# Performance work log

Hardware: AMD Instinct MI355X
Metric: run time of the kernel (lower is better)

## Reference

```python
import math
import jax, jax.numpy as jnp
from jax import lax

D_MODEL = 2048
BATCH = 8
SEQ = 2048
DEPTH = 4

GRID_W = 64
CTX_LEN = 256
N_MIXERS = 2
N_FOURIER_LAYERS = (DEPTH + 1) // 2
N_SSD_LAYERS = DEPTH // 2
FOURIER_GROUPS = 8
SSD_EXPAND = 2
SSD_D_INNER = SSD_EXPAND * D_MODEL
SSD_HEAD_DIM = 64
SSD_HEADS = SSD_D_INNER // SSD_HEAD_DIM
SSD_GROUPS = 8
SSD_STATE = 128
SSD_CONV = 3
SSD_CHUNK = 128
SSD_GN = SSD_GROUPS * SSD_STATE
SSD_STATE_COLS = SSD_D_INNER + SSD_GN + 2 * SSD_HEADS
SSD_IN_DIM = SSD_STATE_COLS + SSD_GN + SSD_D_INNER
SSD_CONV_DIM = SSD_D_INNER + 2 * SSD_GN
D_FF = 5632
FFN_CONV = 3
EPS = 1e-6
MOD_SCALE = 0.5
DT_MIN = 1e-3
DT_MAX = 1e-1
A_MIN = 1.0
A_MAX = 16.0


def rmsnorm(x, g):
    xf = x.astype(jnp.float32)
    y = xf * lax.rsqrt(jnp.mean(xf * xf, axis=-1, keepdims=True) + EPS)
    return (y * g.astype(jnp.float32)).astype(x.dtype)


def modulate(h, shift, scale):
    return h * (1 + scale) + shift


def dwconv1d(u, w, b):
    K = w.shape[0]
    pad = K // 2
    L = u.shape[1]
    up = jnp.pad(u, ((0, 0), (pad, pad), (0, 0)))
    out = up[:, 0:L] * w[0]
    for k in range(1, K):
        out = out + up[:, k:k + L] * w[k]
    return out + b


def dwconv2d_grid(u, w, b):
    Bsz, L, C = u.shape
    rows = L // GRID_W
    kh, kw = w.shape[0], w.shape[1]
    g = jnp.pad(u.reshape(Bsz, rows, GRID_W, C), ((0, 0), (kh // 2, kh // 2), (kw // 2, kw // 2), (0, 0)))
    out = b
    for i in range(kh):
        for j in range(kw):
            out = out + g[:, i:i + rows, j:j + GRID_W] * w[i, j]
    return out.reshape(Bsz, L, C)


def fourier_mix(h, w):
    Bsz, L, D = h.shape
    hg = h.astype(jnp.float32).reshape(Bsz, L, FOURIER_GROUPS, D // FOURIER_GROUPS)
    f = jnp.fft.fft2(hg, axes=(1, 3), norm="ortho").real
    return f.reshape(Bsz, L, D).astype(h.dtype) @ w


def conv_ffn(h, w_up, w_down, conv_fn):
    gate, val = jnp.split(h @ w_up, 2, axis=-1)
    return (jax.nn.silu(conv_fn(gate)) * val) @ w_down


def ssd_chunked(xs, dt, a, bm, cm, h0, with_output):
    f32 = jnp.float32
    Bsz, L, H, P = xs.shape
    G, N = bm.shape[-2], bm.shape[-1]
    R = H // G
    nc = L // SSD_CHUNK
    dtc = dt.astype(f32).reshape(Bsz, nc, SSD_CHUNK, G, R)
    xdt = xs.astype(f32).reshape(Bsz, nc, SSD_CHUNK, G, R, P) * dtc[..., None]
    acs = jnp.cumsum(dtc * a.astype(f32).reshape(G, R), axis=2)
    bmc = bm.astype(f32).reshape(Bsz, nc, SSD_CHUNK, G, N)
    decay_to_end = jnp.exp(acs[:, :, -1:] - acs)
    states = jnp.einsum('bcsgn,bcsgr,bcsgrp->bcgrpn', bmc, decay_to_end, xdt)

    def step(h, inp):
        s, d = inp
        return h * jnp.exp(d)[..., None, None] + s, h

    h_init = h0.astype(f32).reshape(Bsz, G, R, P, N)
    final, h_in = lax.scan(step, h_init, (jnp.moveaxis(states, 1, 0), jnp.moveaxis(acs[:, :, -1], 1, 0)))
    final = final.reshape(Bsz, H, P, N)
    if not with_output:
        return None, final
    h_in = jnp.moveaxis(h_in, 0, 1)
    cmc = cm.astype(f32).reshape(Bsz, nc, SSD_CHUNK, G, N)
    acs_t = jnp.moveaxis(acs, 2, -1)
    seg = acs_t[..., :, None] - acs_t[..., None, :]
    lower = jnp.tril(jnp.ones((SSD_CHUNK, SSD_CHUNK), dtype=bool))
    decay = jnp.exp(jnp.where(lower, seg, -jnp.inf))
    scores = jnp.einsum('bclgn,bcsgn->bcgls', cmc, bmc)
    y_diag = jnp.einsum('bcgls,bcgrls,bcsgrp->bclgrp', scores, decay, xdt)
    y_off = jnp.einsum('bclgn,bcgrpn,bclgr->bclgrp', cmc, h_in, jnp.exp(acs))
    return (y_diag + y_off).reshape(Bsz, L, H, P), final


def ssd_branch_inputs(h, w_in, conv_w, conv_b, full):
    Bsz, L, _ = h.shape
    xb_dim = SSD_D_INNER + SSD_GN
    p = h @ (w_in if full else w_in[:, :SSD_STATE_COLS])
    xb = jax.nn.silu(dwconv1d(p[..., :xb_dim], conv_w[:, :xb_dim], conv_b[:xb_dim]))
    xs = xb[..., :SSD_D_INNER].reshape(Bsz, L, SSD_HEADS, SSD_HEAD_DIM)
    bm = xb[..., SSD_D_INNER:].reshape(Bsz, L, SSD_GROUPS, SSD_STATE)
    dt_raw = p[..., xb_dim:SSD_STATE_COLS].reshape(Bsz, L, 2, SSD_HEADS)
    if not full:
        return xs, bm, dt_raw, None, None
    cpre = p[..., SSD_STATE_COLS:SSD_STATE_COLS + SSD_GN]
    cm = jax.nn.silu(dwconv1d(cpre, conv_w[:, xb_dim:], conv_b[xb_dim:])).reshape(Bsz, L, SSD_GROUPS, SSD_STATE)
    z = p[..., SSD_STATE_COLS + SSD_GN:]
    return xs, bm, dt_raw, cm, z


def bidir_ssd(xs, bm, cm, dt_raw, dt_bias, a_log, d_skip, h0_fwd, h0_bwd, with_output):
    f32 = jnp.float32
    dt = jax.nn.softplus(dt_raw.astype(f32) + dt_bias.astype(f32))
    a = -jnp.exp(a_log.astype(f32))

    def rev(t):
        return None if t is None else jnp.flip(t, axis=1)

    y_f, h_f = ssd_chunked(xs, dt[:, :, 0], a[0], bm, cm, h0_fwd, with_output)
    y_b, h_b = ssd_chunked(rev(xs), rev(dt[:, :, 1]), a[1], rev(bm), rev(cm), h0_bwd, with_output)
    if not with_output:
        return None, h_f, h_b
    skip = (d_skip[0] + d_skip[1]).astype(f32)[:, None] * xs.astype(f32)
    return y_f + rev(y_b) + skip, h_f, h_b


def ssd_gated_out(y, z, norm_g, w_out):
    Bsz, L = y.shape[0], y.shape[1]
    g = y.reshape(Bsz, L, SSD_GROUPS, SSD_D_INNER // SSD_GROUPS) * jax.nn.silu(
        z.astype(jnp.float32)).reshape(Bsz, L, SSD_GROUPS, SSD_D_INNER // SSD_GROUPS)
    g = g * lax.rsqrt(jnp.mean(g * g, axis=-1, keepdims=True) + EPS)
    g = g.reshape(Bsz, L, SSD_D_INNER) * norm_g.astype(jnp.float32)
    return g.astype(z.dtype) @ w_out


def ssd_mixer(a_lat, a_ctx, w_in, conv_w, conv_b, dt_bias, a_log, d_skip, norm_g, w_out, ctx_out):
    Bsz = a_lat.shape[0]
    zeros = jnp.zeros((Bsz, SSD_HEADS, SSD_HEAD_DIM, SSD_STATE), jnp.float32)
    cx, cb, cdt, cc, cz = ssd_branch_inputs(a_ctx, w_in, conv_w, conv_b, ctx_out)
    y_ctx, h_f, h_b = bidir_ssd(cx, cb, cc, cdt, dt_bias, a_log, d_skip, zeros, zeros, ctx_out)
    lx, lb, ldt, lc, lz = ssd_branch_inputs(a_lat, w_in, conv_w, conv_b, True)
    y_lat, _, _ = bidir_ssd(lx, lb, lc, ldt, dt_bias, a_log, d_skip, h_f, h_b, True)
    out_lat = ssd_gated_out(y_lat, lz, norm_g, w_out)
    out_ctx = ssd_gated_out(y_ctx, cz, norm_g, w_out) if ctx_out else None
    return out_lat, out_ctx


def setup_inputs(seed: int = 0) -> dict:
    key = jax.random.key(seed)
    ks = jax.random.split(key, 24)
    f32 = jnp.float32
    n_a, n_b = N_FOURIER_LAYERS, N_SSD_LAYERS

    def dense(k, shape, fan_in, scale=1.0):
        return jax.random.normal(k, shape, f32) * (scale * fan_in ** -0.5)

    def gain(k, shape):
        return 1.0 + 0.05 * jax.random.normal(k, shape, f32)

    def small(k, shape):
        return 0.02 * jax.random.normal(k, shape, f32)

    dt = jnp.exp(jax.random.uniform(ks[13], (n_b, 2, SSD_HEADS), f32, math.log(DT_MIN), math.log(DT_MAX)))
    dt_bias = dt + jnp.log(-jnp.expm1(-dt))
    a_log = jnp.log(jax.random.uniform(ks[14], (n_b, 2, SSD_HEADS), f32, A_MIN, A_MAX))
    return {
        "x": jax.random.normal(ks[0], (BATCH, SEQ, D_MODEL), f32),
        "c": jax.random.normal(ks[1], (BATCH, D_MODEL), f32),
        "ctx": jax.random.normal(ks[2], (BATCH, CTX_LEN, D_MODEL), f32),
        "c_ctx": jax.random.normal(ks[3], (D_MODEL,), f32),
        "w_mod": dense(ks[4], (DEPTH, D_MODEL, 6 * D_MODEL), D_MODEL, MOD_SCALE),
        "b_mod": small(ks[5], (DEPTH, 6 * D_MODEL)),
        "norm_mix_g": gain(ks[6], (DEPTH, D_MODEL)),
        "norm_ffn_g": gain(ks[7], (DEPTH, D_MODEL)),
        "four_w": dense(ks[8], (n_a, D_MODEL, D_MODEL), D_MODEL),
        "ssd_w_in": dense(ks[9], (n_b, D_MODEL, SSD_IN_DIM), D_MODEL),
        "ssd_conv_w": dense(ks[10], (n_b, SSD_CONV, SSD_CONV_DIM), SSD_CONV),
        "ssd_conv_b": small(ks[11], (n_b, SSD_CONV_DIM)),
        "ssd_dt_bias": dt_bias,
        "ssd_a_log": a_log,
        "ssd_d": 1.0 + 0.1 * jax.random.normal(ks[12], (n_b, 2, SSD_HEADS), f32),
        "ssd_norm_g": gain(ks[15], (n_b, SSD_D_INNER)),
        "ssd_w_out": dense(ks[16], (n_b, SSD_D_INNER, D_MODEL), SSD_D_INNER),
        "ffn_w_up": dense(ks[17], (DEPTH, D_MODEL, 2 * D_FF), D_MODEL),
        "ffn_conv_w": dense(ks[18], (DEPTH, FFN_CONV, FFN_CONV, D_FF), FFN_CONV * FFN_CONV),
        "ffn_conv_b": small(ks[19], (DEPTH, D_FF)),
        "ffn_w_down": dense(ks[20], (DEPTH, D_FF, D_MODEL), D_FF),
        "final_g": gain(ks[21], (D_MODEL,)),
    }


def reference(x, c, ctx, c_ctx, w_mod, b_mod, norm_mix_g, norm_ffn_g, four_w, ssd_w_in, ssd_conv_w,
              ssd_conv_b, ssd_dt_bias, ssd_a_log, ssd_d, ssd_norm_g, ssd_w_out, ffn_w_up, ffn_conv_w,
              ffn_conv_b, ffn_w_down, final_g):
    s_lat = jax.nn.silu(c)
    s_ctx = jax.nn.silu(c_ctx)
    for i in range(DEPTH):
        last = i == DEPTH - 1
        is_ssd = (i % N_MIXERS) == 1
        j = i // N_MIXERS
        sh1, sc1, g1, sh2, sc2, g2 = jnp.split((s_lat @ w_mod[i] + b_mod[i])[:, None, :], 6, axis=-1)
        a_lat = modulate(rmsnorm(x, norm_mix_g[i]), sh1, sc1)
        if (not last) or is_ssd:
            n_cols = 2 * D_MODEL if last else 6 * D_MODEL
            m_ctx = jnp.split(s_ctx @ w_mod[i][:, :n_cols] + b_mod[i][:n_cols], n_cols // D_MODEL)
            a_ctx = modulate(rmsnorm(ctx, norm_mix_g[i]), m_ctx[0], m_ctx[1])
        if is_ssd:
            y_lat, y_ctx = ssd_mixer(a_lat, a_ctx, ssd_w_in[j], ssd_conv_w[j], ssd_conv_b[j], ssd_dt_bias[j],
                                     ssd_a_log[j], ssd_d[j], ssd_norm_g[j], ssd_w_out[j], not last)
        else:
            y_lat = fourier_mix(a_lat, four_w[j])
            y_ctx = None if last else fourier_mix(a_ctx, four_w[j])
        x = x + g1 * y_lat
        b_lat = modulate(rmsnorm(x, norm_ffn_g[i]), sh2, sc2)
        x = x + g2 * conv_ffn(b_lat, ffn_w_up[i], ffn_w_down[i],
                              lambda u: dwconv2d_grid(u, ffn_conv_w[i], ffn_conv_b[i]))
        if not last:
            ctx = ctx + m_ctx[2] * y_ctx
            b_ctx = modulate(rmsnorm(ctx, norm_ffn_g[i]), m_ctx[3], m_ctx[4])
            ctx = ctx + m_ctx[5] * conv_ffn(b_ctx, ffn_w_up[i], ffn_w_down[i],
                                            lambda u: dwconv1d(u, ffn_conv_w[i][FFN_CONV // 2], ffn_conv_b[i]))
    return rmsnorm(x, final_g)
```

## Files before the change

kernel.hip:

```cpp
#include <hip/hip_runtime.h>
#include <cstdio>
#include <cstdint>

#define LAS __attribute__((address_space(3)))
#define GAS __attribute__((address_space(1)))
typedef unsigned short bf16_t;
typedef short bf16x8 __attribute__((ext_vector_type(8)));
typedef float f32x4 __attribute__((ext_vector_type(4)));
typedef float f32x2 __attribute__((ext_vector_type(2)));
typedef unsigned u32x4 __attribute__((ext_vector_type(4)));
typedef unsigned u32x2 __attribute__((ext_vector_type(2)));

#ifndef MK_N_LAUNCHES
#define MK_N_LAUNCHES 1
#endif

constexpr int D = 2048, NB = 8, LSEQ = 2048, LCTX = 256, DEPTH = 4;
constexpr int MLAT = NB * LSEQ, MCTX = NB * LCTX, MALL = MLAT + MCTX;
constexpr int DFF = 5632, DI = 4096, GNW = 1024, NH = 64, NS = 128;
constexpr int XBC = DI + 2 * GNW;
constexpr int INW = 10368, INP = 10496;
constexpr int MODW = 6 * D;
constexpr float EPS = 1e-6f;
constexpr float LOG2E = 1.4426950408889634f;
// ... 428 lines not shown
        *(f32x4*)(mod + e) = s; }
}

__device__ __forceinline__ void norm_mod_phase(Frame& F, int L, const float* gvec, int sh_chunk, int nrows, const float* pg, const float* xlat, const float* xctx) {
    fresh_ids(F);
    const int gw = blockIdx.x * NWAVES + F.wave, NGW = F.G * NWAVES, lane = F.lane;
    const float* mod = (const float*)(F.ws + WS_MOD) + (size_t)L * 9 * MODW; bf16_t* A = (bf16_t*)(F.ws + WS_A);
    for (int r = gw; r < nrows; r += NGW) {
        const int bidx = r < MLAT ? (r >> 11) : 8;
        const f32x4* xr = (const f32x4*)(r < MLAT ? xlat + (size_t)r * D : xctx + (size_t)(r - MLAT) * D) + lane;
        f32x4 v[8]; float ss = 0.f;
#pragma unroll
        for (int j = 0; j < 8; ++j) v[j] = xr[64 * j];
        if (pg != nullptr && r < MLAT) {
            const u32x2* yp = (const u32x2*)((const bf16_t*)(F.ws + WS_Y) + (size_t)r * D) + lane; const f32x4* gq = (const f32x4*)(pg + (size_t)bidx * MODW) + lane; f32x4* xw_ = (f32x4*)(F.out + (size_t)r * D) + lane;
#pragma unroll
            for (int j = 0; j < 8; ++j) { const u32x2 yy = yp[64 * j]; const f32x4 y4 = {bf_lo(yy.x), bf_hi(yy.x), bf_lo(yy.y), bf_hi(yy.y)}; v[j] += gq[64 * j] * y4; xw_[64 * j] = v[j]; }
        }
        if (pg != nullptr && r >= MLAT) {
            const f32x4* pp = (const f32x4*)((const float*)(F.ws + WS_PART) + (size_t)(r - MLAT) * D) + lane; const f32x4* gq = (const f32x4*)(pg + (size_t)8 * MODW) + lane; f32x4* xw_ = (f32x4*)((float*)(F.ws + WS_XC) + (size_t)(r - MLAT) * D) + lane;
#pragma unroll
            for (int j = 0; j < 8; ++j) { const f32x4 p = (pp[64 * j] + pp[64 * j + (size_t)MCTX * D / 4]) + (pp[64 * j + (size_t)2 * MCTX * D / 4] + pp[64 * j + (size_t)3 * MCTX * D / 4]); v[j] += gq[64 * j] * p; xw_[64 * j] = v[j]; }
        }
#pragma unroll
        for (int j = 0; j < 8; ++j) ss += (v[j].x * v[j].x + v[j].y * v[j].y) + (v[j].z * v[j].z + v[j].w * v[j].w);
        const float rstd = rsqrtf(wave_sum(ss, lane) * (1.0f / D) + EPS);
        const f32x4* gp = (const f32x4*)gvec + lane; const f32x4* shp = (const f32x4*)(mod + (size_t)bidx * MODW + sh_chunk * D) + lane; const f32x4* scp = shp + D / 4;
        u32x2* o = (u32x2*)(A + (size_t)r * D) + lane;
#pragma unroll
        for (int j = 0; j < 8; ++j) { const f32x4 g = gp[64 * j], sh = shp[64 * j], sc = scp[64 * j]; const f32x4 y = v[j] * rstd * g * (sc + 1.0f) + sh;
            u32x2 w; w.x = cvt_pk_bf16(y.x, y.y); w.y = cvt_pk_bf16(y.z, y.w); o[64 * j] = w; }
    }
}
__device__ __forceinline__ void final_norm_phase(Frame& F) {
    fresh_ids(F);
    const int gw = blockIdx.x * NWAVES + F.wave, NGW = F.G * NWAVES, lane = F.lane;
    const f32x4* gp = (const f32x4*)F.in[I_FING] + lane;
    for (int r = gw; r < MLAT; r += NGW) {
        f32x4* xr = (f32x4*)(F.out + (size_t)r * D) + lane;
        const u32x2* yp = (const u32x2*)((const bf16_t*)(F.ws + WS_Y) + (size_t)r * D) + lane; const f32x4* gq = (const f32x4*)((const float*)(F.ws + WS_MOD) + ((size_t)(DEPTH - 1) * 9 + (r >> 11)) * MODW + 5 * D) + lane;
        f32x4 v[8]; float ss = 0.f;
#pragma unroll
        for (int j = 0; j < 8; ++j) { const u32x2 yy = yp[64 * j]; const f32x4 y4 = {bf_lo(yy.x), bf_hi(yy.x), bf_lo(yy.y), bf_hi(yy.y)}; v[j] = xr[64 * j] + gq[64 * j] * y4;
            ss += (v[j].x * v[j].x + v[j].y * v[j].y) + (v[j].z * v[j].z + v[j].w * v[j].w); }
        const float rstd = rsqrtf(wave_sum(ss, lane) * (1.0f / D) + EPS);
#pragma unroll
        for (int j = 0; j < 8; ++j) xr[64 * j] = v[j] * rstd * gp[64 * j];
    }
}

__device__ __forceinline__ void unpack8(const u32x4 w, float (&f)[8]) {
    f[0] = bf_lo(w.x); f[1] = bf_hi(w.x); f[2] = bf_lo(w.y); f[3] = bf_hi(w.y); f[4] = bf_lo(w.z); f[5] = bf_hi(w.z); f[6] = bf_lo(w.w); f[7] = bf_hi(w.w);
}
__device__ __forceinline__ u32x4 pack8(const float (&f)[8]) { u32x4 w; w.x = cvt_pk_bf16(f[0], f[1]); w.y = cvt_pk_bf16(f[2], f[3]); w.z = cvt_pk_bf16(f[4], f[5]); w.w = cvt_pk_bf16(f[6], f[7]); return w; }

__device__ __forceinline__ void fft8_phase(Frame& F) {
    fresh_ids(F);
    const int gw = blockIdx.x * NWAVES + F.wave, NGW = F.G * NWAVES, lane = F.lane;
    const bf16_t* pqt = (const bf16_t*)(F.ws + WS_PQT); bf16_t* vt = (bf16_t*)(F.ws + WS_VT);
    float twc[8][4], tws[8][4];
#pragma unroll
    for (int k1 = 0; k1 < 8; ++k1)
#pragma unroll
        for (int e = 0; e < 4; ++e) { const int idx = (4 * lane + e) * k1; const float a = (float)idx * (1.0f / 1024.0f); twc[k1][e] = cospif(a); tws[k1][e] = sinpif(a); }
    constexpr float R2 = 0.70710678118654752f;
    for (int row = gw; row < NB * D; row += NGW) {
        const bf16_t* src = pqt + (size_t)row * 4096 + 4 * lane;
        u32x2 rp[8], rq[8];
#pragma unroll
        for (int l1 = 0; l1 < 8; ++l1) { rp[l1] = *(const u32x2*)(src + 256 * l1); rq[l1] = *(const u32x2*)(src + 2048 + 256 * l1); }
        const int b = row >> 11, n = row & 2047;
        bf16_t* dst = vt + (((size_t)b * 8) * 2048 + n) * 512 + 4 * lane;
        float vr[8][4], vi[8][4];
#pragma unroll
        for (int e = 0; e < 4; ++e) {
            float xr[8], xi[8];
#pragma unroll
            for (int l1 = 0; l1 < 8; ++l1) { const unsigned wp = (e < 2) ? rp[l1].x : rp[l1].y, wq = (e < 2) ? rq[l1].x : rq[l1].y; xr[l1] = (e & 1) ? bf_hi(wp) : bf_lo(wp); xi[l1] = -((e & 1) ? bf_hi(wq) : bf_lo(wq)); }
            const float a0r = xr[0] + xr[4], a0i = xi[0] + xi[4], a1r = xr[0] - xr[4], a1i = xi[0] - xi[4], a2r = xr[2] + xr[6], a2i = xi[2] + xi[6], a3r = xr[2] - xr[6], a3i = xi[2] - xi[6];
            const float a4r = xr[1] + xr[5], a4i = xi[1] + xi[5], a5r = xr[1] - xr[5], a5i = xi[1] - xi[5], a6r = xr[3] + xr[7], a6i = xi[3] + xi[7], a7r = xr[3] - xr[7], a7i = xi[3] - xi[7];
            const float b0r = a0r + a2r, b0i = a0i + a2i, b2r = a0r - a2r, b2i = a0i - a2i, b1r = a1r + a3i, b1i = a1i - a3r, b3r = a1r - a3i, b3i = a1i + a3r;
            const float c0r = a4r + a6r, c0i = a4i + a6i, c2r = a4r - a6r, c2i = a4i - a6i, c1r = a5r + a7i, c1i = a5i - a7r, c3r = a5r - a7i, c3i = a5i + a7r;
            const float d1r = (c1r + c1i) * R2, d1i = (c1i - c1r) * R2, d2r = c2i, d2i = -c2r, d3r = (c3i - c3r) * R2, d3i = -(c3r + c3i) * R2;
            float yr[8], yi[8];
            yr[0] = b0r + c0r; yi[0] = b0i + c0i; yr[4] = b0r - c0r; yi[4] = b0i - c0i;
            yr[1] = b1r + d1r; yi[1] = b1i + d1i; yr[5] = b1r - d1r; yi[5] = b1i - d1i;
            yr[2] = b2r + d2r; yi[2] = b2i + d2i; yr[6] = b2r - d2r; yi[6] = b2i - d2i;
            yr[3] = b3r + d3r; yi[3] = b3i + d3i; yr[7] = b3r - d3r; yi[7] = b3i - d3i;
#pragma unroll
            for (int k1 = 0; k1 < 8; ++k1) { const float c = twc[k1][e], sn = tws[k1][e]; vr[k1][e] = yr[k1] * c + yi[k1] * sn; vi[k1][e] = yi[k1] * c - yr[k1] * sn; }
        }
#pragma unroll
        for (int k1 = 0; k1 < 8; ++k1) { u32x2 o; o.x = cvt_pk_bf16(vr[k1][0], vr[k1][1]); o.y = cvt_pk_bf16(vr[k1][2], vr[k1][3]); *(u32x2*)(dst + (size_t)k1 * 2048 * 512) = o;
            u32x2 p; p.x = cvt_pk_bf16(vi[k1][0], vi[k1][1]); p.y = cvt_pk_bf16(vi[k1][2], vi[k1][3]); *(u32x2*)(dst + (size_t)k1 * 2048 * 512 + 256) = p; }
    }
}

__device__ __forceinline__ void ssd_conv_phase(Frame& F, int j, bool skip_ctx_c) {
    fresh_ids(F);
    const int gw = blockIdx.x * NWAVES + F.wave, NGW = F.G * NWAVES, lane = F.lane, cq = lane & 7, tq = lane >> 3;
    const bf16_t* pre = (const bf16_t*)(F.ws + WS_XBCP);
    const float* cw = F.in[I_CONVW] + (size_t)j * 3 * XBC; const float* cb_ = F.in[I_CONVB] + (size_t)j * XBC;
    bf16_t* xst = (bf16_t*)(F.ws + WS_XST); bf16_t* bm = (bf16_t*)(F.ws + WS_BM); bf16_t* bmt = (bf16_t*)(F.ws + WS_BMT); bf16_t* cm = (bf16_t*)(F.ws + WS_CM);
    constexpr int NTB = MALL / 64, NCB = XBC / 64;
    for (int job = gw; job < NTB * NCB; job += NGW) {
        const int cb = job % NCB, tb = job / NCB;
        const int rb = tb * 64;
        if (skip_ctx_c && rb >= MLAT && cb >= 80) continue;
        int seq0, T, sb;
        if (rb < MLAT) { sb = rb >> 11; seq0 = sb << 11; T = LSEQ; } else { sb = (rb - MLAT) >> 8; seq0 = MLAT + (sb << 8); T = LCTX; }
        const int tl = rb - seq0 + tq * 8;
        const int c0 = cb * 64 + cq * 8;
        float w0[8], w1[8], w2[8], bi[8];
        { const f32x4* p = (const f32x4*)(cw + c0); const f32x4 a = p[0], b = p[1]; w0[0] = a.x; w0[1] = a.y; w0[2] = a.z; w0[3] = a.w; w0[4] = b.x; w0[5] = b.y; w0[6] = b.z; w0[7] = b.w; }
        { const f32x4* p = (const f32x4*)(cw + XBC + c0); const f32x4 a = p[0], b = p[1]; w1[0] = a.x; w1[1] = a.y; w1[2] = a.z; w1[3] = a.w; w1[4] = b.x; w1[5] = b.y; w1[6] = b.z; w1[7] = b.w; }
        { const f32x4* p = (const f32x4*)(cw + 2 * XBC + c0); const f32x4 a = p[0], b = p[1]; w2[0] = a.x; w2[1] = a.y; w2[2] = a.z; w2[3] = a.w; w2[4] = b.x; w2[5] = b.y; w2[6] = b.z; w2[7] = b.w; }
        { const f32x4* p = (const f32x4*)(cb_ + c0); const f32x4 a = p[0], b = p[1]; bi[0] = a.x; bi[1] = a.y; bi[2] = a.z; bi[3] = a.w; bi[4] = b.x; bi[5] = b.y; bi[6] = b.z; bi[7] = b.w; }
        u32x4 raw[10];
#pragma unroll
        for (int i = 0; i < 10; ++i) { const int tt = tl - 1 + i; raw[i] = (tt >= 0 && tt < T) ? *(const u32x4*)(pre + (size_t)(seq0 + tt) * XBC + c0) : (u32x4){0u, 0u, 0u, 0u}; }
        float o[8][8];
        { float pa[8], pb[8], pc[8]; unpack8(raw[0], pa); unpack8(raw[1], pb);
#pragma unroll
          for (int i = 0; i < 8; ++i) { unpack8(raw[i + 2], pc);
#pragma unroll
              for (int c = 0; c < 8; ++c) o[i][c] = silu_f(bi[c] + w0[c] * pa[c] + w1[c] * pb[c] + w2[c] * pc[c]);
#pragma unroll
              for (int c = 0; c < 8; ++c) { pa[c] = pb[c]; pb[c] = pc[c]; } } }
        if (cb < 64) {
            bf16_t* dst = (rb < MLAT) ? xst + ((size_t)sb * DI + c0) * LSEQ + tl : xst + (size_t)NB * DI * LSEQ + ((size_t)sb * DI + c0) * LCTX + tl;
#pragma unroll
            for (int c = 0; c < 8; ++c) { float t8[8];
#pragma unroll
                for (int i = 0; i < 8; ++i) t8[i] = o[i][c];
                *(u32x4*)(dst + (size_t)c * T) = pack8(t8); }
        } else if (cb < 80) {
            const int cc = c0 - DI;
#pragma unroll
            for (int i = 0; i < 8; ++i) *(u32x4*)(bm + (size_t)(seq0 + tl + i) * GNW + cc) = pack8(o[i]);
            bf16_t* dst = (rb < MLAT) ? bmt + ((size_t)sb * GNW + cc) * LSEQ + tl : bmt + (size_t)NB * GNW * LSEQ + ((size_t)sb * GNW + cc) * LCTX + tl;
#pragma unroll
            for (int c = 0; c < 8; ++c) { float t8[8];
#pragma unroll
                for (int i = 0; i < 8; ++i) t8[i] = o[i][c];
                *(u32x4*)(dst + (size_t)c * T) = pack8(t8); }
        } else {
            const int cc = c0 - DI - GNW;
#pragma unroll
            for (int i = 0; i < 8; ++i) *(u32x4*)(cm + (size_t)(seq0 + tl + i) * GNW + cc) = pack8(o[i]);
        }
    }
}

__device__ __forceinline__ void unpack4(const u32x2 w, float (&f)[4]) { f[0] = bf_lo(w.x); f[1] = bf_hi(w.x); f[2] = bf_lo(w.y); f[3] = bf_hi(w.y); }
__device__ __forceinline__ void ffn_conv_phase(Frame& F, int L, int nrows, bool probe_alt = false) {
    fresh_ids(F); (void)probe_alt;
    const int gw = blockIdx.x * NWAVES + F.wave, NGW = F.G * NWAVES;
    const bf16_t* gate = (const bf16_t*)(F.ws + WS_GATE); bf16_t* val = (bf16_t*)(F.ws + WS_VAL);
    const float* cw = F.in[I_FCW] + (size_t)L * 9 * DFF; const float* cb_ = F.in[I_FCB] + (size_t)L * DFF;
    constexpr int NCB = DFF / 64, NLAT = NCB * NB * 8 * 2;
    const int nctx = (nrows > MLAT) ? NCB * (MCTX / 64) : 0;
    for (int job = gw; job < NLAT + nctx; job += NGW) {
        const int lane = fresh_lane(), cq = lane & 15, tq = lane >> 4;
        if (job < NLAT) {
            const int half = job & 1, gs = (job >> 1) & 7, b = (job >> 4) & 7, cb = job >> 7;
            const int c0 = cb * 64 + cq * 4, col0 = half * 32 + tq * 8, gr0 = gs * 4, base = b * LSEQ;
            u32x2 raw[6][10];
#pragma unroll
            for (int wr_ = 0; wr_ < 6; ++wr_) { const int gr = gr0 - 1 + wr_; const bool rowok = gr >= 0 && gr < 32;
#pragma unroll
                for (int i = 0; i < 10; ++i) { const int col = col0 - 1 + i; raw[wr_][i] = (rowok && col >= 0 && col < 64) ? *(const u32x2*)(gate + (size_t)(base + gr * 64 + col) * DFF + c0) : (u32x2){0u, 0u}; } }
            const f32x4 bias = *(const f32x4*)(cb_ + c0);
#pragma unroll
            for (int orow = 0; orow < 4; ++orow) {
                float acc[8][4];
#pragma unroll
                for (int i = 0; i < 8; ++i) { acc[i][0] = bias.x; acc[i][1] = bias.y; acc[i][2] = bias.z; acc[i][3] = bias.w; }
#pragma unroll
                for (int dr = 0; dr < 3; ++dr) {
                    float w[3][4];
#pragma unroll
                    for (int dc = 0; dc < 3; ++dc) { const f32x4 a = *(const f32x4*)(cw + (size_t)(dr * 3 + dc) * DFF + c0); w[dc][0] = a.x; w[dc][1] = a.y; w[dc][2] = a.z; w[dc][3] = a.w; }
                    float pa[4], pb[4], pc[4]; unpack4(raw[orow + dr][0], pa); unpack4(raw[orow + dr][1], pb);
#pragma unroll
                    for (int i = 0; i < 8; ++i) { unpack4(raw[orow + dr][i + 2], pc);
#pragma unroll
                        for (int c = 0; c < 4; ++c) acc[i][c] += w[0][c] * pa[c] + w[1][c] * pb[c] + w[2][c] * pc[c];
#pragma unroll
                        for (int c = 0; c < 4; ++c) { pa[c] = pb[c]; pb[c] = pc[c]; } }
                }
                bf16_t* vrow = val + (size_t)(base + (gr0 + orow) * 64 + col0) * DFF + c0;
                u32x2 rv[8];
#pragma unroll
                for (int i = 0; i < 8; ++i) rv[i] = *(const u32x2*)(vrow + (size_t)i * DFF);
#pragma unroll
                for (int i = 0; i < 8; ++i) { float v[4]; unpack4(rv[i], v);
#pragma unroll
                    for (int c = 0; c < 4; ++c) v[c] *= silu_f(acc[i][c]);
                    u32x2 o; o.x = cvt_pk_bf16(v[0], v[1]); o.y = cvt_pk_bf16(v[2], v[3]); *(u32x2*)(vrow + (size_t)i * DFF) = o; }
            }
        } else {
            const int cj = job - NLAT, cb = cj / (MCTX / 64), tb = cj % (MCTX / 64);
            const int q = tb & 3, base = MLAT + (tb >> 2) * LCTX, c0 = cb * 64 + cq * 4;
            const f32x4 bias = *(const f32x4*)(cb_ + c0);
            float w[3][4];
#pragma unroll
            for (int dc = 0; dc < 3; ++dc) { const f32x4 a = *(const f32x4*)(cw + (size_t)(3 + dc) * DFF + c0); w[dc][0] = a.x; w[dc][1] = a.y; w[dc][2] = a.z; w[dc][3] = a.w; }
#pragma unroll
            for (int hh = 0; hh < 2; ++hh) {
                const int t0 = q * 64 + hh * 32 + tq * 8;
                u32x2 raw[10];
#pragma unroll
                for (int i = 0; i < 10; ++i) { const int t = t0 - 1 + i; raw[i] = (t >= 0 && t < LCTX) ? *(const u32x2*)(gate + (size_t)(base + t) * DFF + c0) : (u32x2){0u, 0u}; }
                bf16_t* vrow = val + (size_t)(base + t0) * DFF + c0;
                u32x2 rv[8];
#pragma unroll
                for (int i = 0; i < 8; ++i) rv[i] = *(const u32x2*)(vrow + (size_t)i * DFF);
                float pa[4], pb[4], pc[4]; unpack4(raw[0], pa); unpack4(raw[1], pb);
#pragma unroll
                for (int i = 0; i < 8; ++i) { unpack4(raw[i + 2], pc); float v[4]; unpack4(rv[i], v);
                    const float a0 = bias.x + w[0][0] * pa[0] + w[1][0] * pb[0] + w[2][0] * pc[0], a1 = bias.y + w[0][1] * pa[1] + w[1][1] * pb[1] + w[2][1] * pc[1];
                    const float a2 = bias.z + w[0][2] * pa[2] + w[1][2] * pb[2] + w[2][2] * pc[2], a3 = bias.w + w[0][3] * pa[3] + w[1][3] * pb[3] + w[2][3] * pc[3];
                    v[0] *= silu_f(a0); v[1] *= silu_f(a1); v[2] *= silu_f(a2); v[3] *= silu_f(a3);
                    u32x2 o; o.x = cvt_pk_bf16(v[0], v[1]); o.y = cvt_pk_bf16(v[2], v[3]); *(u32x2*)(vrow + (size_t)i * DFF) = o;
#pragma unroll
                    for (int c = 0; c < 4; ++c) { pa[c] = pb[c]; pb[c] = pc[c]; } }
            }
        }
    }
}

__device__ __forceinline__ void ssd_gate_norm_phase(Frame& F, int j, int nrows) {
    fresh_ids(F);
    const int gw = blockIdx.x * NWAVES + F.wave, NGW = F.G * NWAVES, lane = F.lane;
    bf16_t* yf = (bf16_t*)(F.ws + WS_XBCP); const bf16_t* yb = (const bf16_t*)(F.ws + WS_YB); const bf16_t* z = (const bf16_t*)(F.ws + WS_Z);
    const float* ng = F.in[I_SNG] + (size_t)j * DI;
    for (int r = gw; r < nrows; r += NGW) {
#pragma unroll 4
        for (int g = 0; g < 8; ++g) { const size_t off = (size_t)r * DI + g * 512 + lane * 8;
            float a[8], b[8], zz[8]; unpack8(*(const u32x4*)(yf + off), a); unpack8(*(const u32x4*)(yb + off), b); unpack8(*(const u32x4*)(z + off), zz);
            float ss = 0.f;
#pragma unroll
            for (int c = 0; c < 8; ++c) { a[c] = (a[c] + b[c]) * silu_f(zz[c]); ss += a[c] * a[c]; }
            const float rs = rsqrtf(wave_sum(ss, lane) * (1.0f / 512.0f) + EPS);
            const f32x4* gp = (const f32x4*)(ng + g * 512 + lane * 8); const f32x4 g0 = gp[0], g1 = gp[1];
            a[0] *= rs * g0.x; a[1] *= rs * g0.y; a[2] *= rs * g0.z; a[3] *= rs * g0.w; a[4] *= rs * g1.x; a[5] *= rs * g1.y; a[6] *= rs * g1.z; a[7] *= rs * g1.w;
            *(u32x4*)(yf + off) = pack8(a); }
    }
}

__device__ __forceinline__ float softplus_f(float x) { return x > 20.f ? x : log1pf(expf(x)); }
__device__ __forceinline__ float incl_scan64(float v, int lane) {
#pragma unroll
    for (int o = 1; o < 64; o <<= 1) { const float t = __builtin_bit_cast(float, __builtin_amdgcn_ds_bpermute(((lane - o) & 63) << 2, __builtin_bit_cast(int, v))); if (lane >= o) v += t; }
    return v;
}
template <int MODE> __device__ __forceinline__ void ssd_scan_phase(Frame& F, int j, bool ctx_out) {
    fresh_ids(F);
    const int w = F.wave;
    LAS unsigned char* CS = F.lds; LAS unsigned char* BS = F.lds + 32768; LAS unsigned char* GS = F.lds + 65536;
    LAS float* tab = (LAS float*)(F.lds + 98304 + w * 2048);
    const bf16_t* cm = (const bf16_t*)(F.ws + WS_CM); const bf16_t* bm = (const bf16_t*)(F.ws + WS_BM); const bf16_t* bmt = (const bf16_t*)(F.ws + WS_BMT); const bf16_t* xst = (const bf16_t*)(F.ws + WS_XST);
    const float* dtb = (const float*)(F.ws + WS_DT);
#define SCAN_DMA(dstbase, srcptr_row0, pitch_elems) do { _Pragma("unroll") for (int q_ = 0; q_ < 4; ++q_) { const int idx_ = tid + 512 * q_, row_ = idx_ >> 4, c16_ = (idx_ & 15) ^ (row_ & 15); \
        __builtin_amdgcn_global_load_lds((const unsigned*)((srcptr_row0) + (size_t)row_ * (pitch_elems) + c16_ * 8), (LAS unsigned*)((dstbase) + (w * 64 + 512 * q_) * 16), 16, 0, 0); } } while (0)
    for (int item = blockIdx.x; item < 256; item += F.G) {
        const int ph = item & 1, dir = (item >> 1) & 1, g = (item >> 2) & 7, b = item >> 5, h = g * 8 + w;
        const float a_h = -expf(F.in[I_ALOG][(j * 2 + dir) * NH + h]) * LOG2E;
        const float dtbias = F.in[I_DTB][(j * 2 + dir) * NH + h];
        const float dsk = dir == 0 ? F.in[I_DSK][(j * 2 + 0) * NH + h] + F.in[I_DSK][(j * 2 + 1) * NH + h] : 0.f;
        bf16_t* yout = dir == 0 ? (bf16_t*)(F.ws + WS_XBCP) : (bf16_t*)(F.ws + WS_YB);
        f32x4 hT[8][2];
#pragma unroll
        for (int nt = 0; nt < 8; ++nt) { hT[nt][0] = (f32x4){0.f, 0.f, 0.f, 0.f}; hT[nt][1] = (f32x4){0.f, 0.f, 0.f, 0.f}; }
        for (int k = 0; k < 18; ++k) {
            const bool isctx = k < 2; const int cc = isctx ? (dir == 0 ? k : 1 - k) : (dir == 0 ? k - 2 : 17 - k);
            const int row0 = isctx ? MLAT + b * LCTX + cc * 128 : b * LSEQ + cc * 128, T = isctx ? LCTX : LSEQ;
            const bf16_t* xp = isctx ? xst + (size_t)NB * DI * LSEQ + ((size_t)(b * DI + h * 64 + ph * 32)) * LCTX + cc * 128 : xst + ((size_t)(b * DI + h * 64 + ph * 32)) * LSEQ + cc * 128;
            const bf16_t* btp = isctx ? bmt + (size_t)NB * GNW * LSEQ + ((size_t)(b * GNW + g * 128)) * LCTX + cc * 128 : bmt + ((size_t)(b * GNW + g * 128)) * LSEQ + cc * 128;
            const bool need_y = ctx_out || !isctx;
            __builtin_amdgcn_sched_barrier(0);
            const int lane = fresh_lane(), fr = lane & 15, fq = lane >> 4, tid = w * 64 + lane;
            const bf16_t* xl = xp + (size_t)fr * T + 8 * fq;
            bf16x8 xf[2][4];
#pragma unroll
            for (int pt = 0; pt < 2; ++pt)
#pragma unroll
                for (int ks = 0; ks < 4; ++ks) xf[pt][ks] = *(const bf16x8*)(xl + (size_t)(16 * pt) * T + 32 * ks);
            const float dtr0 = dtb[(size_t)(row0 + lane) * 128 + dir * 64 + h], dtr1 = dtb[(size_t)(row0 + 64 + lane) * 128 + dir * 64 + h];
            __syncthreads();
            if (need_y && !(MODE & 8)) { SCAN_DMA(CS, cm + (size_t)row0 * GNW + g * 128, GNW); SCAN_DMA(BS, bm + (size_t)row0 * GNW + g * 128, GNW); }
            float tot = -1.f;
            if (!(MODE & 16)) {
                const float dt0 = softplus_f(dtr0 + dtbias), dt1 = softplus_f(dtr1 + dtbias);
                const float dA0 = dt0 * a_h, dA1 = dt1 * a_h;
                const float p0 = incl_scan64(dA0, lane), tot0 = __builtin_bit_cast(float, __builtin_amdgcn_readlane(__builtin_bit_cast(int, p0), 63)), p1 = incl_scan64(dA1, lane) + tot0; tot = __builtin_bit_cast(float, __builtin_amdgcn_readlane(__builtin_bit_cast(int, p1), 63));
                const float c0 = dir == 0 ? p0 : tot - p0 + dA0, c1 = dir == 0 ? p1 : tot - p1 + dA1;
                tab[lane] = c0; tab[64 + lane] = c1; tab[128 + lane] = dt0; tab[192 + lane] = dt1;
                tab[256 + lane] = dt0 * exp2f(tot - c0); tab[320 + lane] = dt1 * exp2f(tot - c1);
                asm volatile("" ::: "memory");
                const int r0 = dir == 0 ? (lane | 31) : (lane & ~31);
                tab[384 + lane] = dt0 * __builtin_amdgcn_exp2f(tab[r0] - c0); tab[448 + lane] = dt1 * __builtin_amdgcn_exp2f(tab[64 + r0] - c1);
            }
            VM_WAIT(); __syncthreads();
            bf16x8 xs2[2][4];
#pragma unroll
            for (int ks = 0; ks < 4; ++ks) { const f32x4 fa = *(const LAS f32x4*)(tab + 384 + 32 * ks + 8 * fq), fb = *(const LAS f32x4*)(tab + 384 + 32 * ks + 8 * fq + 4);
#pragma unroll
                for (int pt = 0; pt < 2; ++pt) { float xv[8]; unpack8(__builtin_bit_cast(u32x4, xf[pt][ks]), xv);
                    xv[0] *= fa.x; xv[1] *= fa.y; xv[2] *= fa.z; xv[3] *= fa.w; xv[4] *= fb.x; xv[5] *= fb.y; xv[6] *= fb.z; xv[7] *= fb.w;
                    xs2[pt][ks] = __builtin_bit_cast(bf16x8, pack8(xv)); } }
            if (need_y && !(MODE & 2)) {
                bf16x8 cf[4];
#pragma unroll
                for (int ks = 0; ks < 4; ++ks) cf[ks] = *(const LAS bf16x8*)(CS + (16 * w + fr) * 256 + (((4 * ks + fq) ^ fr) << 4));
#pragma unroll 2
                for (int st = 0; st < 8; ++st) { f32x4 acc = (f32x4){0.f, 0.f, 0.f, 0.f};
#pragma unroll
                    for (int ks = 0; ks < 4; ++ks) { const bf16x8 bfr = *(const LAS bf16x8*)(BS + (16 * st + fr) * 256 + (((4 * ks + fq) ^ fr) << 4)); acc = __builtin_amdgcn_mfma_f32_16x16x32_bf16(bfr, cf[ks], acc, 0, 0, 0); }
                    u32x2 o; o.x = cvt_pk_bf16(acc[0], acc[1]); o.y = cvt_pk_bf16(acc[2], acc[3]);
                    *(LAS u32x2*)(GS + (16 * w + fr) * 256 + (((2 * st + (fq >> 1)) ^ fr) << 4) + (fq & 1) * 8) = o; }
            }
            __syncthreads();
            if (!(MODE & 8)) SCAN_DMA(BS, btp, T);
            if (need_y && !(MODE & 1)) {
                bf16x8 hf[2][4];
#pragma unroll
                for (int pt = 0; pt < 2; ++pt)
#pragma unroll
                    for (int q = 0; q < 4; ++q) { const f32x4 lo4 = hT[2 * q][pt], hi4 = hT[2 * q + 1][pt]; u32x4 o; o.x = cvt_pk_bf16(lo4[0], lo4[1]); o.y = cvt_pk_bf16(lo4[2], lo4[3]); o.z = cvt_pk_bf16(hi4[0], hi4[1]); o.w = cvt_pk_bf16(hi4[2], hi4[3]);
                        hf[pt][q] = __builtin_bit_cast(bf16x8, o); }
#pragma unroll 1
                for (int lt = 0; lt < 8; ++lt) {
                    const int l = 16 * lt + fr; const float cl = tab[l];
                    f32x4 accd[2], acco[2];
                    accd[0] = accd[1] = acco[0] = acco[1] = (f32x4){0.f, 0.f, 0.f, 0.f};
                    const int kd = lt >> 1;
                    const bf16x8 xa = *(const bf16x8*)(xl + 32 * kd), xb = *(const bf16x8*)(xl + (size_t)16 * T + 32 * kd);
#pragma unroll
                    for (int ks = 0; ks < 4; ++ks) {
                        const bool full = dir == 0 ? (ks < kd) : (ks > kd);
                        if (full) {
                            const bf16x8 gf = *(const LAS bf16x8*)(GS + l * 256 + (((4 * ks + fq) ^ fr) << 4));
                            const float f1 = __builtin_amdgcn_exp2f(cl - tab[dir == 0 ? 32 * ks + 31 : 32 * ks]);
                            const f32x4 z4 = (f32x4){0.f, 0.f, 0.f, 0.f};
                            const f32x4 t0 = __builtin_amdgcn_mfma_f32_16x16x32_bf16(xs2[0][ks], gf, z4, 0, 0, 0), t1 = __builtin_amdgcn_mfma_f32_16x16x32_bf16(xs2[1][ks], gf, z4, 0, 0, 0);
                            accd[0] += t0 * f1; accd[1] += t1 * f1;
                        }
                    }
#pragma unroll
                    for (int q = 0; q < 4; ++q) {
                        const u32x2 lo = *(const LAS u32x2*)(CS + l * 256 + (((4 * q + (fq >> 1)) ^ fr) << 4) + (fq & 1) * 8), hi = *(const LAS u32x2*)(CS + l * 256 + (((4 * q + 2 + (fq >> 1)) ^ fr) << 4) + (fq & 1) * 8);
                        u32x4 c4; c4.x = lo.x; c4.y = lo.y; c4.z = hi.x; c4.w = hi.y; const bf16x8 cfr = __builtin_bit_cast(bf16x8, c4);
                        acco[0] = __builtin_amdgcn_mfma_f32_16x16x32_bf16(hf[0][q], cfr, acco[0], 0, 0, 0);
                        acco[1] = __builtin_amdgcn_mfma_f32_16x16x32_bf16(hf[1][q], cfr, acco[1], 0, 0, 0);
                    }
                    {
                        float gg[8]; unpack8(*(const LAS u32x4*)(GS + l * 256 + (((4 * kd + fq) ^ fr) << 4)), gg);
                        const f32x4 ca = *(const LAS f32x4*)(tab + 32 * kd + 8 * fq), cb = *(const LAS f32x4*)(tab + 32 * kd + 8 * fq + 4);
                        const f32x4 da = *(const LAS f32x4*)(tab + 128 + 32 * kd + 8 * fq), db = *(const LAS f32x4*)(tab + 128 + 32 * kd + 8 * fq + 4);
                        const float cs[8] = {ca.x, ca.y, ca.z, ca.w, cb.x, cb.y, cb.z, cb.w}, ds[8] = {da.x, da.y, da.z, da.w, db.x, db.y, db.z, db.w};
                        float m[8];
#pragma unroll
                        for (int jj = 0; jj < 8; ++jj) { const int s = 32 * kd + 8 * fq + jj; const bool valid = dir == 0 ? (s <= l) : (s >= l);
                            const float e = valid ? __builtin_amdgcn_exp2f(cl - cs[jj]) : 0.f; m[jj] = gg[jj] * e * ds[jj]; if (dir == 0 && s == l) m[jj] += dsk; }
                        const bf16x8 mf = __builtin_bit_cast(bf16x8, pack8(m));
                        accd[0] = __builtin_amdgcn_mfma_f32_16x16x32_bf16(xa, mf, accd[0], 0, 0, 0);
                        accd[1] = __builtin_amdgcn_mfma_f32_16x16x32_bf16(xb, mf, accd[1], 0, 0, 0);
                    }
                    const float el = __builtin_amdgcn_exp2f(cl);
#pragma unroll
                    for (int pt = 0; pt < 2; ++pt) { const f32x4 y = accd[pt] + acco[pt] * el; u32x2 o; o.x = cvt_pk_bf16(y[0], y[1]); o.y = cvt_pk_bf16(y[2], y[3]);
                        *(u32x2*)(yout + (size_t)(row0 + l) * DI + h * 64 + ph * 32 + 16 * pt + 4 * fq) = o; }
                }
            }
            VM_WAIT(); __syncthreads();
            if (!(MODE & 4)) {
                const float dec = exp2f(tot);
#pragma unroll
                for (int nt = 0; nt < 8; ++nt) { hT[nt][0] *= dec; hT[nt][1] *= dec; }
                bf16x8 xw[2][4];
// ... 123 lines not shown
```

Measured before the change: 9.767 ms.

## Retile gated FFN depthwise conv to per-row jobs with 16-byte channel vectors

Rewrites the ConvFFN depthwise-conv phase so each job covers one 64-token grid row by 64 channels. Each lane now handles 8 channels by 8 tokens using 16-byte loads, and the latent and context paths are merged into a single code path. The third halo row and the value rows are loaded while the first rows are being accumulated, to overlap memory latency with math. In exchange, halo reuse across output rows is lost: each row now reads 3 input rows, where before 6 rows were shared by 4 outputs. Register pressure per lane also rises.

```diff
diff --git a/kernel.hip b/kernel.hip
--- a/kernel.hip
+++ b/kernel.hip
@@ -604,81 +604,48 @@
     }
 }
 
-__device__ __forceinline__ void unpack4(const u32x2 w, float (&f)[4]) { f[0] = bf_lo(w.x); f[1] = bf_hi(w.x); f[2] = bf_lo(w.y); f[3] = bf_hi(w.y); }
 __device__ __forceinline__ void ffn_conv_phase(Frame& F, int L, int nrows, bool probe_alt = false) {
-    fresh_ids(F); (void)probe_alt;
+    fresh_ids(F);
     const int gw = blockIdx.x * NWAVES + F.wave, NGW = F.G * NWAVES;
     const bf16_t* gate = (const bf16_t*)(F.ws + WS_GATE); bf16_t* val = (bf16_t*)(F.ws + WS_VAL);
     const float* cw = F.in[I_FCW] + (size_t)L * 9 * DFF; const float* cb_ = F.in[I_FCB] + (size_t)L * DFF;
-    constexpr int NCB = DFF / 64, NLAT = NCB * NB * 8 * 2;
-    const int nctx = (nrows > MLAT) ? NCB * (MCTX / 64) : 0;
-    for (int job = gw; job < NLAT + nctx; job += NGW) {
-        const int lane = fresh_lane(), cq = lane & 15, tq = lane >> 4;
-        if (job < NLAT) {
-            const int half = job & 1, gs = (job >> 1) & 7, b = (job >> 4) & 7, cb = job >> 7;
-            const int c0 = cb * 64 + cq * 4, col0 = half * 32 + tq * 8, gr0 = gs * 4, base = b * LSEQ;
-            u32x2 raw[6][10];
-#pragma unroll
-            for (int wr_ = 0; wr_ < 6; ++wr_) { const int gr = gr0 - 1 + wr_; const bool rowok = gr >= 0 && gr < 32;
-#pragma unroll
-                for (int i = 0; i < 10; ++i) { const int col = col0 - 1 + i; raw[wr_][i] = (rowok && col >= 0 && col < 64) ? *(const u32x2*)(gate + (size_t)(base + gr * 64 + col) * DFF + c0) : (u32x2){0u, 0u}; } }
-            const f32x4 bias = *(const f32x4*)(cb_ + c0);
-#pragma unroll
-            for (int orow = 0; orow < 4; ++orow) {
-                float acc[8][4];
-#pragma unroll
-                for (int i = 0; i < 8; ++i) { acc[i][0] = bias.x; acc[i][1] = bias.y; acc[i][2] = bias.z; acc[i][3] = bias.w; }
-#pragma unroll
-                for (int dr = 0; dr < 3; ++dr) {
-                    float w[3][4];
-#pragma unroll
-                    for (int dc = 0; dc < 3; ++dc) { const f32x4 a = *(const f32x4*)(cw + (size_t)(dr * 3 + dc) * DFF + c0); w[dc][0] = a.x; w[dc][1] = a.y; w[dc][2] = a.z; w[dc][3] = a.w; }
-                    float pa[4], pb[4], pc[4]; unpack4(raw[orow + dr][0], pa); unpack4(raw[orow + dr][1], pb);
-#pragma unroll
-                    for (int i = 0; i < 8; ++i) { unpack4(raw[orow + dr][i + 2], pc);
-#pragma unroll
-                        for (int c = 0; c < 4; ++c) acc[i][c] += w[0][c] * pa[c] + w[1][c] * pb[c] + w[2][c] * pc[c];
-#pragma unroll
-                        for (int c = 0; c < 4; ++c) { pa[c] = pb[c]; pb[c] = pc[c]; } }
-                }
-                bf16_t* vrow = val + (size_t)(base + (gr0 + orow) * 64 + col0) * DFF + c0;
-                u32x2 rv[8];
-#pragma unroll
-                for (int i = 0; i < 8; ++i) rv[i] = *(const u32x2*)(vrow + (size_t)i * DFF);
-#pragma unroll
-                for (int i = 0; i < 8; ++i) { float v[4]; unpack4(rv[i], v);
-#pragma unroll
-                    for (int c = 0; c < 4; ++c) v[c] *= silu_f(acc[i][c]);
-                    u32x2 o; o.x = cvt_pk_bf16(v[0], v[1]); o.y = cvt_pk_bf16(v[2], v[3]); *(u32x2*)(vrow + (size_t)i * DFF) = o; }
-            }
-        } else {
-            const int cj = job - NLAT, cb = cj / (MCTX / 64), tb = cj % (MCTX / 64);
-            const int q = tb & 3, base = MLAT + (tb >> 2) * LCTX, c0 = cb * 64 + cq * 4;
-            const f32x4 bias = *(const f32x4*)(cb_ + c0);
-            float w[3][4];
-#pragma unroll
-            for (int dc = 0; dc < 3; ++dc) { const f32x4 a = *(const f32x4*)(cw + (size_t)(3 + dc) * DFF + c0); w[dc][0] = a.x; w[dc][1] = a.y; w[dc][2] = a.z; w[dc][3] = a.w; }
-#pragma unroll
-            for (int hh = 0; hh < 2; ++hh) {
-                const int t0 = q * 64 + hh * 32 + tq * 8;
-                u32x2 raw[10];
-#pragma unroll
-                for (int i = 0; i < 10; ++i) { const int t = t0 - 1 + i; raw[i] = (t >= 0 && t < LCTX) ? *(const u32x2*)(gate + (size_t)(base + t) * DFF + c0) : (u32x2){0u, 0u}; }
-                bf16_t* vrow = val + (size_t)(base + t0) * DFF + c0;
-                u32x2 rv[8];
-#pragma unroll
-                for (int i = 0; i < 8; ++i) rv[i] = *(const u32x2*)(vrow + (size_t)i * DFF);
-                float pa[4], pb[4], pc[4]; unpack4(raw[0], pa); unpack4(raw[1], pb);
-#pragma unroll
-                for (int i = 0; i < 8; ++i) { unpack4(raw[i + 2], pc); float v[4]; unpack4(rv[i], v);
-                    const float a0 = bias.x + w[0][0] * pa[0] + w[1][0] * pb[0] + w[2][0] * pc[0], a1 = bias.y + w[0][1] * pa[1] + w[1][1] * pb[1] + w[2][1] * pc[1];
-                    const float a2 = bias.z + w[0][2] * pa[2] + w[1][2] * pb[2] + w[2][2] * pc[2], a3 = bias.w + w[0][3] * pa[3] + w[1][3] * pb[3] + w[2][3] * pc[3];
-                    v[0] *= silu_f(a0); v[1] *= silu_f(a1); v[2] *= silu_f(a2); v[3] *= silu_f(a3);
-                    u32x2 o; o.x = cvt_pk_bf16(v[0], v[1]); o.y = cvt_pk_bf16(v[2], v[3]); *(u32x2*)(vrow + (size_t)i * DFF) = o;
-#pragma unroll
-                    for (int c = 0; c < 4; ++c) { pa[c] = pb[c]; pb[c] = pc[c]; } }
-            }
-        }
+    const int NTB = nrows / 64; constexpr int NCB = DFF / 64;
+    for (int job = gw; job < NTB * NCB; job += NGW) {
+        const int lane = fresh_lane(), cq = lane & 7, tq = lane >> 3;
+        const int cb = job / NTB, tb = job % NTB;
+        const int rb = tb * 64, c0 = cb * 64 + cq * 8;
+        const bool lat = rb < MLAT;
+        const int gr = lat ? (tb & 31) : 0, base = lat ? (rb - gr * 64) : (MLAT + (((rb - MLAT) >> 8) << 8)), q = lat ? 0 : (((rb - MLAT) >> 6) & 3);
+        u32x4 raw[3][10], rv[8];
+#define FFN_LOAD_ROW(dr) do { const bool rowok_ = lat ? (gr + (dr) - 1 >= 0 && gr + (dr) - 1 < 32) : ((dr) == 1); const int rbase_ = lat ? base + (gr + (dr) - 1) * 64 : base + q * 64; \
+            _Pragma("unroll") for (int i_ = 0; i_ < 10; ++i_) { const int col_ = tq * 8 - 1 + i_; const bool ok_ = rowok_ && (lat ? (col_ >= 0 && col_ < 64) : (q * 64 + col_ >= 0 && q * 64 + col_ < LCTX)); \
+                raw[dr][i_] = ok_ ? *(const u32x4*)(gate + (size_t)(rbase_ + col_) * DFF + c0) : (u32x4){0u, 0u, 0u, 0u}; } } while (0)
+#define FFN_ACC_ROW(dr) do { float w_[3][8]; \
+            _Pragma("unroll") for (int dc_ = 0; dc_ < 3; ++dc_) { const f32x4* p_ = (const f32x4*)(cw + (size_t)((dr) * 3 + dc_) * DFF + c0); const f32x4 a_ = p_[0], b_ = p_[1]; \
+                w_[dc_][0] = a_.x; w_[dc_][1] = a_.y; w_[dc_][2] = a_.z; w_[dc_][3] = a_.w; w_[dc_][4] = b_.x; w_[dc_][5] = b_.y; w_[dc_][6] = b_.z; w_[dc_][7] = b_.w; } \
+            float pa_[8], pb_[8], pc_[8]; unpack8(raw[dr][0], pa_); unpack8(raw[dr][1], pb_); \
+            _Pragma("unroll") for (int i_ = 0; i_ < 8; ++i_) { unpack8(raw[dr][i_ + 2], pc_); \
+                _Pragma("unroll") for (int c_ = 0; c_ < 8; ++c_) acc[i_][c_] += w_[0][c_] * pa_[c_] + w_[1][c_] * pb_[c_] + w_[2][c_] * pc_[c_]; \
+                _Pragma("unroll") for (int c_ = 0; c_ < 8; ++c_) { pa_[c_] = pb_[c_]; pb_[c_] = pc_[c_]; } } } while (0)
+        FFN_LOAD_ROW(0); FFN_LOAD_ROW(1);
+        float acc[8][8];
+        { const f32x4* p = (const f32x4*)(cb_ + c0); const f32x4 a = p[0], b = p[1];
+#pragma unroll
+          for (int i = 0; i < 8; ++i) { acc[i][0] = a.x; acc[i][1] = a.y; acc[i][2] = a.z; acc[i][3] = a.w; acc[i][4] = b.x; acc[i][5] = b.y; acc[i][6] = b.z; acc[i][7] = b.w; } }
+        FFN_ACC_ROW(0);
+        asm volatile("" ::: "memory");
+        FFN_LOAD_ROW(2);
+#pragma unroll
+        for (int i = 0; i < 8; ++i) rv[i] = *(const u32x4*)(val + (size_t)(rb + tq * 8 + i) * DFF + c0);
+        FFN_ACC_ROW(1);
+        FFN_ACC_ROW(2);
+#undef FFN_LOAD_ROW
+#undef FFN_ACC_ROW
+#pragma unroll
+        for (int i = 0; i < 8; ++i) { bf16_t* vp = val + (size_t)(rb + tq * 8 + i) * DFF + c0; float v[8]; unpack8(rv[i], v);
+#pragma unroll
+            for (int c = 0; c < 8; ++c) v[c] *= silu_f(acc[i][c]);
+            *(u32x4*)(probe_alt ? vp + (size_t)202 * MiB / 2 : vp) = pack8(v); }
     }
 }
 
```

Measured after the change: 9.715 ms. Within noise of the previous version (-0.5%).
